# Kernel tuning notes

Measured on AMD Instinct MI355X. Metric: run time of the kernel, lower is better.

The kernel has to match this reference:

```python
"""Hybrid bidirectional encoder trunk: DEPTH post-norm (DeepNorm) layers, each with
a parallel-branch token mixer (short gated conv | GQA with qk-RMSNorm and 2-D axial
rotary | FNet-style grouped 2-D Fourier mixing) merged by per-channel sigmoid gates,
followed by a ConvGLU channel mixer. The same parameters serve two request groups.

Inputs:  x_prompt (BATCH, SEQ, D_MODEL), x_sample (DEC_BATCH, DEC_SEQ, D_MODEL),
         per-layer weights stacked on a leading DEPTH axis.
Outputs: (y_prompt (BATCH, SEQ, D_MODEL), y_sample (DEC_BATCH, DEC_SEQ, D_MODEL)).
"""
import jax, jax.numpy as jnp
from jax import lax

D_MODEL = 2048
BATCH = 1
SEQ = 8192
DEPTH = 4
DEC_BATCH = 1
DEC_SEQ = 16384

GRID_W = 64
D_CONV = 512
CONV_WIDTH = 3
N_HEADS = 8
N_KV_HEADS = 2
HEAD_DIM = 128
D_ATTN = N_HEADS * HEAD_DIM
D_KV = N_KV_HEADS * HEAD_DIM
Q_BLOCK = 128
ROPE_THETA = 10000.0
N_FOURIER_GROUPS = 4
FOURIER_GROUP = 128
D_FOURIER = N_FOURIER_GROUPS * FOURIER_GROUP
N_BRANCHES = 3
D_IN = 3 * D_CONV + D_ATTN + 2 * D_KV + D_FOURIER + N_BRANCHES * D_MODEL
D_FF = 5632
LN_EPS = 1e-5
QK_EPS = 1e-6
DEEPNORM_ALPHA = (2 * DEPTH) ** 0.25
DEEPNORM_BETA = (8 * DEPTH) ** -0.25


def _split_points():
    sizes = [D_CONV, D_CONV, D_CONV, D_ATTN, D_KV, D_KV, D_FOURIER]
    pts, acc = [], 0
    for s in sizes:
        acc += s
        pts.append(acc)
    return pts


def layer_norm(x, g, b):
    xf = x.astype(jnp.float32)
    mu = jnp.mean(xf, axis=-1, keepdims=True)
    xc = xf - mu
    var = jnp.mean(xc * xc, axis=-1, keepdims=True)
    y = xc * lax.rsqrt(var + LN_EPS) * g.astype(jnp.float32) + b.astype(jnp.float32)
    return y.astype(x.dtype)


def rms_norm(x, g):
    xf = x.astype(jnp.float32)
    y = xf * lax.rsqrt(jnp.mean(xf * xf, axis=-1, keepdims=True) + QK_EPS) * g.astype(jnp.float32)
    return y.astype(x.dtype)


def dwconv3(x, w):
    xp = jnp.pad(x, ((0, 0), (1, 1), (0, 0)))
    return xp[:, :-2] * w[0] + xp[:, 1:-1] * w[1] + xp[:, 2:] * w[2]


def axial_rope_tables(seq_len, dtype):
    rows = seq_len // GRID_W
    row = jnp.repeat(jnp.arange(rows, dtype=jnp.float32), GRID_W)
    col = jnp.tile(jnp.arange(GRID_W, dtype=jnp.float32), rows)
    half = HEAD_DIM // 2
    inv_freq = ROPE_THETA ** (-jnp.arange(0, half, 2, dtype=jnp.float32) / half)
    ang = jnp.stack([row[:, None] * inv_freq, col[:, None] * inv_freq], axis=1)
    ang = ang[:, None, :, None, :]
    return jnp.cos(ang).astype(dtype), jnp.sin(ang).astype(dtype)


def apply_axial_rope(x, cos, sin):
    shp = x.shape
    xr = x.reshape(shp[:-1] + (2, 2, HEAD_DIM // 4))
    rot = jnp.stack([-xr[..., 1, :], xr[..., 0, :]], axis=-2)
    return (xr * cos + rot * sin).reshape(shp)


def block_attention(q, k, v):
    b, s = q.shape[0], q.shape[1]
    n_blk = s // Q_BLOCK
    grp = N_HEADS // N_KV_HEADS
    qb = (q * (HEAD_DIM ** -0.5)).reshape(b, n_blk, Q_BLOCK, N_KV_HEADS, grp, HEAD_DIM)
    qb = qb.transpose(1, 0, 2, 3, 4, 5)

    def one_block(qblk):
        sc = jnp.einsum('bqkgd,bskd->bkgqs', qblk, k, preferred_element_type=jnp.float32)
        p = jax.nn.softmax(sc, axis=-1).astype(v.dtype)
        return jnp.einsum('bkgqs,bskd->bqkgd', p, v)

    ob = lax.map(one_block, qb)
    return ob.transpose(1, 0, 2, 3, 4, 5).reshape(b, s, D_ATTN)


def token_mixer(x, w_in, conv_w, q_gain, k_gain, w_conv_out, w_attn_out, w_fourier_out, w_o, cos, sin):
    b, s, _ = x.shape
    u = x @ w_in
    cb, cc, cx, q, k, v, f, g = jnp.split(u, _split_points(), axis=-1)
    y_a = (cb * dwconv3(cc * cx, conv_w)) @ w_conv_out
    q = apply_axial_rope(rms_norm(q.reshape(b, s, N_HEADS, HEAD_DIM), q_gain), cos, sin)
    k = apply_axial_rope(rms_norm(k.reshape(b, s, N_KV_HEADS, HEAD_DIM), k_gain), cos, sin)
    v = v.reshape(b, s, N_KV_HEADS, HEAD_DIM)
    y_b = block_attention(q, k, v) @ w_attn_out
    ff = f.reshape(b, s, N_FOURIER_GROUPS, FOURIER_GROUP).astype(jnp.float32)
    fr = jnp.fft.fft2(ff, axes=(1, 3), norm='ortho').real.astype(x.dtype).reshape(b, s, D_FOURIER)
    y_c = fr @ w_fourier_out
    gates = jax.nn.sigmoid(g.astype(jnp.float32)).astype(x.dtype).reshape(b, s, N_BRANCHES, D_MODEL)
    merged = gates[:, :, 0] * y_a + gates[:, :, 1] * y_b + gates[:, :, 2] * y_c
    return merged @ w_o


def channel_mixer(x, w_up, ffn_conv_w, w_down):
    hg, hv = jnp.split(x @ w_up, 2, axis=-1)
    h = jax.nn.silu(dwconv3(hg, ffn_conv_w)) * hv
    return h @ w_down


def trunk(x, w_in, conv_w, q_gain, k_gain, w_conv_out, w_attn_out, w_fourier_out, w_o,
          ln1_g, ln1_b, w_up, ffn_conv_w, w_down, ln2_g, ln2_b):
    cos, sin = axial_rope_tables(x.shape[1], x.dtype)
    for l in range(DEPTH):
        t = token_mixer(x, w_in[l], conv_w[l], q_gain[l], k_gain[l], w_conv_out[l],
                        w_attn_out[l], w_fourier_out[l], w_o[l], cos, sin)
        x = layer_norm(DEEPNORM_ALPHA * x + t, ln1_g[l], ln1_b[l])
        c = channel_mixer(x, w_up[l], ffn_conv_w[l], w_down[l])
        x = layer_norm(DEEPNORM_ALPHA * x + c, ln2_g[l], ln2_b[l])
    return x


def _normal(k, shape, scale):
    return jax.random.normal(k, shape, jnp.float32) * scale


def setup_inputs(seed: int = 0) -> dict:
    key = jax.random.key(seed)
    ks = jax.random.split(key, 20)
    L = DEPTH
    return {
        'x_prompt': _normal(ks[0], (BATCH, SEQ, D_MODEL), 1.0),
        'x_sample': _normal(ks[1], (DEC_BATCH, DEC_SEQ, D_MODEL), 1.0),
        'w_in': _normal(ks[2], (L, D_MODEL, D_IN), D_MODEL ** -0.5),
        'conv_w': _normal(ks[3], (L, CONV_WIDTH, D_CONV), CONV_WIDTH ** -0.5),
        'q_gain': 1.0 + _normal(ks[4], (L, HEAD_DIM), 0.02),
        'k_gain': 1.0 + _normal(ks[5], (L, HEAD_DIM), 0.02),
        'w_conv_out': _normal(ks[6], (L, D_CONV, D_MODEL), D_CONV ** -0.5),
        'w_attn_out': _normal(ks[7], (L, D_ATTN, D_MODEL), D_ATTN ** -0.5),
        'w_fourier_out': _normal(ks[8], (L, D_FOURIER, D_MODEL), D_FOURIER ** -0.5),
        'w_o': _normal(ks[9], (L, D_MODEL, D_MODEL), DEEPNORM_BETA * D_MODEL ** -0.5),
        'ln1_g': 1.0 + _normal(ks[10], (L, D_MODEL), 0.02),
        'ln1_b': _normal(ks[11], (L, D_MODEL), 0.02),
        'w_up': _normal(ks[12], (L, D_MODEL, 2 * D_FF), D_MODEL ** -0.5),
        'ffn_conv_w': _normal(ks[13], (L, CONV_WIDTH, D_FF), CONV_WIDTH ** -0.5),
        'w_down': _normal(ks[14], (L, D_FF, D_MODEL), DEEPNORM_BETA * D_FF ** -0.5),
        'ln2_g': 1.0 + _normal(ks[15], (L, D_MODEL), 0.02),
        'ln2_b': _normal(ks[16], (L, D_MODEL), 0.02),
    }


def reference(x_prompt, x_sample, w_in, conv_w, q_gain, k_gain, w_conv_out, w_attn_out,
              w_fourier_out, w_o, ln1_g, ln1_b, w_up, ffn_conv_w, w_down, ln2_g, ln2_b):
    y_prompt = trunk(x_prompt, w_in, conv_w, q_gain, k_gain, w_conv_out, w_attn_out,
                     w_fourier_out, w_o, ln1_g, ln1_b, w_up, ffn_conv_w, w_down, ln2_g, ln2_b)
    y_sample = trunk(x_sample, w_in, conv_w, q_gain, k_gain, w_conv_out, w_attn_out,
                     w_fourier_out, w_o, ln1_g, ln1_b, w_up, ffn_conv_w, w_down, ln2_g, ln2_b)
    return (y_prompt, y_sample)
```

## Files before the change

### kernel.hip

```cpp
#include <hip/hip_runtime.h>
#include <cstdio>
#include <cstdint>
#define MK_PER_PHASE_DEFAULT 0
namespace pg8 {
#define PG8_LAS __attribute__((address_space(3)))
typedef unsigned short bf16_t;
typedef short bf16x8 __attribute__((ext_vector_type(8)));
typedef float f32x4 __attribute__((ext_vector_type(4)));
typedef unsigned u32x4 __attribute__((ext_vector_type(4)));
constexpr int BM = 256, BK = 64, HALF = 128, HTB = HALF * BK * 2  , STAGE_BYTES = 8 * HTB, NXCD = 8, WGM = 8;

__host__ __device__ __forceinline__ int lds_byte(int r, int c) { const int st = (r >> 4) * 2 + (c >> 5), rr = r & 15, cc = c & 31, ob = rr * 64 + cc * 2; return st * 1024 + (ob ^ (((ob >> 9) & 1) << 5)); }
__host__ __device__ __forceinline__ void stage_rc(int b, int& R, int& C) { const int st = b / 1024, sb = b % 1024, swz = sb ^ (((sb >> 9) & 1) << 5); R = (st >> 1) * 16 + swz / 64; C = (st & 1) * 32 + (swz % 64) / 2; }
__host__ __device__ __forceinline__ int perm32(int rho) { const int n = rho >> 4, i = rho & 15; return 8 * (i >> 2) + 4 * n + (i & 3); }

struct Unit { int pm, pn; };
struct Gemm { const bf16_t* A; const bf16_t* Bt; int M, N, K; };

struct StaticOrder {
    int nM, nN, nwg, G, c;
    __host__ __device__ void init(int M, int N, int G_, int c_) { nM = M / BM; nN = N / BM; nwg = nM * nN; G = G_; c = c_; }
    __host__ __device__ bool next(int i, Unit& u) const {
        const long L = (long)i * G + c; if (L >= nwg) return false;
        int wgid = (int)L; { const int q = nwg / NXCD, r = nwg % NXCD, xcd = wgid % NXCD, off = wgid / NXCD; wgid = (xcd < r ? xcd * (q + 1) : r * (q + 1) + (xcd - r) * q) + off; }
        const int nig = WGM * nN, gid = wgid / nig, fm = gid * WGM, gsz = (nM - fm) < WGM ? (nM - fm) : WGM;
        u.pm = fm + ((wgid % nig) % gsz); u.pn = (wgid % nig) / gsz; return true;
    }
    __device__ __forceinline__ void a_ready(const Unit&) const {}
    __device__ __forceinline__ void done(const Unit&) const {}
};

__device__ __forceinline__ unsigned cvt_pk_bf16(float lo, float hi) { unsigned r; asm volatile("v_cvt_pk_bf16_f32 %0, %1, %2" : "=v"(r) : "v"(lo), "v"(hi)); return r; }
__device__ __forceinline__ float bf_lo(unsigned w) { return __builtin_bit_cast(float, w << 16); }
__device__ __forceinline__ float bf_hi(unsigned w) { return __builtin_bit_cast(float, w & 0xffff0000u); }
__device__ __forceinline__ float sigmoid_f(float v) { return __builtin_amdgcn_rcpf(1.0f + __builtin_amdgcn_exp2f(v * -1.4426950408889634f)); }

struct EpiU {
    static constexpr bool PERM = true, AFTER_DRAIN = false;
    bf16_t* O; int ldc; int gate_tile0;
    __device__ __forceinline__ void operator()(const f32x4 (&acc)[2][2][4][2], const Unit& u, int wr, int wc, int fr, int fq) const {
        const int row0 = u.pm * BM + wr * 64 + fr, col0 = u.pn * BM + wc * 32 + 8 * fq;
        const bool gate = u.pn >= gate_tile0;
#pragma unroll
        for (int ai = 0; ai < 2; ++ai)
#pragma unroll
            for (int m = 0; m < 4; ++m) { bf16_t* rowp = O + (size_t)(row0 + ai * HALF + m * 16) * ldc + col0;
#pragma unroll
                for (int bj = 0; bj < 2; ++bj) { f32x4 v0 = acc[ai][bj][m][0], v1 = acc[ai][bj][m][1];
                    if (gate) {
#pragma unroll
                        for (int j = 0; j < 4; ++j) { v0[j] = sigmoid_f(v0[j]); v1[j] = sigmoid_f(v1[j]); } }
                    u32x4 w; w.x = cvt_pk_bf16(v0[0], v0[1]); w.y = cvt_pk_bf16(v0[2], v0[3]); w.z = cvt_pk_bf16(v1[0], v1[1]); w.w = cvt_pk_bf16(v1[2], v1[3]);
                    *(u32x4*)(rowp + bj * HALF) = w; } }
    }
};
template <int MODE> struct EpiMerge {
    static constexpr bool PERM = true, AFTER_DRAIN = false;
    bf16_t* MG; int ldc; const bf16_t* G; int ldg;
    __device__ __forceinline__ void operator()(const f32x4 (&acc)[2][2][4][2], const Unit& u, int wr, int wc, int fr, int fq) const {
        const int row0 = u.pm * BM + wr * 64 + fr, col0 = u.pn * BM + wc * 32 + 8 * fq;
#pragma unroll
        for (int ai = 0; ai < 2; ++ai)
#pragma unroll
            for (int m = 0; m < 4; ++m) { const size_t row = (size_t)(row0 + ai * HALF + m * 16); bf16_t* rowp = MG + row * ldc + col0; const bf16_t* gp = G + row * ldg + col0;
#pragma unroll
                for (int bj = 0; bj < 2; ++bj) { const f32x4 a0 = acc[ai][bj][m][0], a1 = acc[ai][bj][m][1];
                    const u32x4 g = *(const u32x4*)(gp + bj * HALF);
                    float r[8] = {bf_lo(g.x) * a0[0], bf_hi(g.x) * a0[1], bf_lo(g.y) * a0[2], bf_hi(g.y) * a0[3], bf_lo(g.z) * a1[0], bf_hi(g.z) * a1[1], bf_lo(g.w) * a1[2], bf_hi(g.w) * a1[3]};
                    if (MODE) { const u32x4 p = *(const u32x4*)(rowp + bj * HALF);
                        r[0] += bf_lo(p.x); r[1] += bf_hi(p.x); r[2] += bf_lo(p.y); r[3] += bf_hi(p.y); r[4] += bf_lo(p.z); r[5] += bf_hi(p.z); r[6] += bf_lo(p.w); r[7] += bf_hi(p.w); }
                    u32x4 w; w.x = cvt_pk_bf16(r[0], r[1]); w.y = cvt_pk_bf16(r[2], r[3]); w.z = cvt_pk_bf16(r[4], r[5]); w.w = cvt_pk_bf16(r[6], r[7]);
                    *(u32x4*)(rowp + bj * HALF) = w; }
                asm volatile("" ::: "memory"); }
    }
};
struct EpiResid {
    static constexpr bool PERM = false, AFTER_DRAIN = false;
    const float* baseP; const float* baseS; int split_pm; float* out; int ldc; float alpha;
    __device__ __forceinline__ void operator()(const f32x4 (&acc)[2][2][4][2], const Unit& u, int wr, int wc, int fr, int fq) const {
        const int row0 = u.pm * BM + wr * 64 + fr, col0 = u.pn * BM + wc * 32 + 4 * fq;
        const float* base = (u.pm < split_pm) ? baseP : baseS;
#pragma unroll
        for (int ai = 0; ai < 2; ++ai)
#pragma unroll
            for (int m = 0; m < 4; ++m) { const size_t off = (size_t)(row0 + ai * HALF + m * 16) * ldc + col0;
#pragma unroll
                for (int bj = 0; bj < 2; ++bj)
#pragma unroll
                    for (int n = 0; n < 2; ++n) { const f32x4 b = *(const f32x4*)(base + off + bj * HALF + n * 16); *(f32x4*)(out + off + bj * HALF + n * 16) = b * alpha + acc[ai][bj][m][n]; }
                asm volatile("" ::: "memory"); }
    }
};

template <class Epi, class Sched, bool ALIGN_EPI = false, bool SP2 = false>
__device__ __forceinline__ void gemm_phase(PG8_LAS unsigned char* lds, const Gemm g, const Sched& S, const Epi& E) {
    int tid_l = threadIdx.x; asm volatile("" : "+v"(tid_l));
    const int tid = tid_l, wid = __builtin_amdgcn_readfirstlane(tid >> 6), lane = tid & 63, wr = wid >> 2, wc = wid & 3, fr = lane & 15, fq = lane >> 4;
    const int K = g.K, nt = K / BK;
    unsigned voffA[2], voffB[2];
#pragma unroll
    for (int i = 0; i < 2; ++i) { int R, C; stage_rc(tid * 16 + i * 8192, R, C); const int Rb = Epi::PERM ? ((R & ~31) + perm32(R & 31)) : R;
        voffA[i] = (unsigned)(R * K + C) * 2u; voffB[i] = (unsigned)(Rb * K + C) * 2u; }
    const size_t kstep = (size_t)(BK * 2);
    const size_t hstep = (size_t)HALF * K * 2;
    const size_t tstep = 2 * hstep;
    const unsigned ldsw = (unsigned)wid * 1024u;
    const int aoff = lds_byte(wr * 64 + fr, fq * 8), boff = lds_byte(wc * 32 + fr, fq * 8);
#define PG8_SA(b, h) (((b) * 2 + (h)) * HTB)
#define PG8_SB(b, h) ((4 + (b) * 2 + (h)) * HTB)
#define PG8_STAGE(bufoff, gbase, voff) do { _Pragma("unroll") for (int _i = 0; _i < 2; ++_i) \
        __builtin_amdgcn_global_load_lds((const unsigned*)((const char*)(gbase) + (voff)[_i]), (PG8_LAS unsigned*)(lds + (bufoff) + ldsw + _i * 8192), 16, 0, 0); } while (0)
#define PG8_LDA(dst, b, h) do { _Pragma("unroll") for (int m = 0; m < 4; ++m) _Pragma("unroll") for (int k = 0; k < 2; ++k) dst[m][k] = *(const PG8_LAS bf16x8*)(lds + PG8_SA(b, h) + aoff + m * 2048 + k * 1024); } while (0)
#define PG8_LDB(dst, b, h) do { _Pragma("unroll") for (int n = 0; n < 2; ++n) _Pragma("unroll") for (int k = 0; k < 2; ++k) dst[n][k] = *(const PG8_LAS bf16x8*)(lds + PG8_SB(b, h) + boff + n * 2048 + k * 1024); } while (0)
#define PG8_MMA(ai, bj, At, Bt) do { __builtin_amdgcn_s_setprio(1); _Pragma("unroll") for (int m = 0; m < 4; ++m) _Pragma("unroll") for (int n = 0; n < 2; ++n) _Pragma("unroll") for (int k = 0; k < 2; ++k) \
        acc[ai][bj][m][n] = __builtin_amdgcn_mfma_f32_16x16x32_bf16(Bt[n][k], At[m][k], acc[ai][bj][m][n], 0, 0, 0); __builtin_amdgcn_s_setprio(0); } while (0)
#define PG8_WAIT_V(n) asm volatile("s_waitcnt vmcnt(" #n ")" ::: "memory")
#define PG8_WAIT_L(n) asm volatile("s_waitcnt lgkmcnt(" #n ")" ::: "memory")
#define PG8_BAR __builtin_amdgcn_s_barrier()
#define PG8_SCHED __builtin_amdgcn_sched_barrier(0)
    Unit cur, nxt; int ui = 0;
    if (!S.next(0, cur)) return;
    f32x4 acc[2][2][4][2];
#pragma unroll
    for (int a = 0; a < 2; ++a)
#pragma unroll
        for (int b = 0; b < 2; ++b)
#pragma unroll
            for (int m = 0; m < 4; ++m)
#pragma unroll
                for (int n = 0; n < 2; ++n) acc[a][b][m][n] = (f32x4){0.f, 0.f, 0.f, 0.f};
    bf16x8 At[4][2], B0[2][2], B1[2][2];
    const char* cA = (const char*)g.A + (size_t)cur.pm * tstep; const char* cB = (const char*)g.Bt + (size_t)cur.pn * tstep;
    S.a_ready(cur);
    if constexpr (SP2) {
        PG8_STAGE(PG8_SB(0, 0), cB, voffB); PG8_STAGE(PG8_SB(0, 1), cB + hstep, voffB); PG8_STAGE(PG8_SA(0, 0), cA, voffA); PG8_STAGE(PG8_SA(0, 1), cA + hstep, voffA);
        if (wr == 1) PG8_BAR;
        PG8_WAIT_V(2); PG8_BAR;
        PG8_STAGE(PG8_SB(1, 0), cB + kstep, voffB); PG8_STAGE(PG8_SA(1, 0), cA + kstep, voffA); PG8_STAGE(PG8_SB(1, 1), cB + hstep + kstep, voffB);
        PG8_WAIT_V(6); PG8_BAR;
    } else {
        PG8_STAGE(PG8_SB(0, 0), cB, voffB); PG8_STAGE(PG8_SA(0, 0), cA, voffA); PG8_STAGE(PG8_SB(0, 1), cB + hstep, voffB); PG8_STAGE(PG8_SA(0, 1), cA + hstep, voffA);
        if (wr == 1) PG8_BAR;
        PG8_WAIT_V(4); PG8_BAR;
        PG8_STAGE(PG8_SB(1, 0), cB + kstep, voffB); PG8_STAGE(PG8_SA(1, 0), cA + kstep, voffA); PG8_STAGE(PG8_SB(1, 1), cB + hstep + kstep, voffB);
        PG8_WAIT_V(6); PG8_BAR;
    }
    for (;;) {
        const bool has_next = S.next(ui + 1, nxt);
        const char* nA = has_next ? (const char*)g.A + (size_t)nxt.pm * tstep : cA; const char* nB = has_next ? (const char*)g.Bt + (size_t)nxt.pn * tstep : cB;
        for (int t = 0; t < nt; t += 2) {
            const bool last = (t == nt - 2);
            const char* a1 = cA + (size_t)(t + 1) * kstep;
            const char* a2 = last ? nA : cA + (size_t)(t + 2) * kstep; const char* b2 = last ? nB : cB + (size_t)(t + 2) * kstep;
            const char* a3 = a2 + kstep; const char* b3 = b2 + kstep;
            if (last && has_next) S.a_ready(nxt);
            if constexpr (SP2) {
            PG8_LDB(B0, 0, 0); PG8_LDB(B1, 0, 1); PG8_SCHED; PG8_LDA(At, 0, 0); PG8_STAGE(PG8_SA(1, 1), a1 + hstep, voffA);
            PG8_WAIT_V(8); PG8_WAIT_L(0); PG8_BAR; PG8_MMA(0, 0, At, B0); PG8_MMA(0, 1, At, B1); PG8_BAR; PG8_SCHED;
            PG8_LDA(At, 0, 1); PG8_STAGE(PG8_SB(0, 0), b2, voffB); PG8_STAGE(PG8_SB(0, 1), b2 + hstep, voffB); PG8_STAGE(PG8_SA(0, 0), a2, voffA);
            PG8_WAIT_V(8); PG8_WAIT_L(0); PG8_BAR; PG8_MMA(1, 0, At, B0); PG8_MMA(1, 1, At, B1); PG8_BAR; PG8_SCHED;
            PG8_LDB(B0, 1, 0); PG8_LDB(B1, 1, 1); PG8_SCHED; PG8_LDA(At, 1, 0); PG8_STAGE(PG8_SA(0, 1), a2 + hstep, voffA);
            PG8_WAIT_V(8); PG8_WAIT_L(0); PG8_BAR; PG8_MMA(0, 0, At, B0); PG8_MMA(0, 1, At, B1); PG8_BAR; PG8_SCHED;
            PG8_LDA(At, 1, 1); PG8_STAGE(PG8_SB(1, 0), b3, voffB); PG8_STAGE(PG8_SB(1, 1), b3 + hstep, voffB); PG8_STAGE(PG8_SA(1, 0), a3, voffA);
            PG8_WAIT_V(8); PG8_WAIT_L(0); PG8_BAR; PG8_MMA(1, 0, At, B0); PG8_MMA(1, 1, At, B1); PG8_BAR; PG8_SCHED;
            } else {
            PG8_LDB(B0, 0, 0); PG8_SCHED; PG8_LDA(At, 0, 0); PG8_STAGE(PG8_SA(1, 1), a1 + hstep, voffA);
            PG8_WAIT_L(8); PG8_BAR; PG8_WAIT_L(0); PG8_MMA(0, 0, At, B0); PG8_BAR; PG8_SCHED;
            PG8_LDB(B1, 0, 1); PG8_STAGE(PG8_SB(0, 0), b2, voffB);
            PG8_BAR; PG8_WAIT_L(0); PG8_MMA(0, 1, At, B1); PG8_BAR;
            PG8_LDA(At, 0, 1); PG8_STAGE(PG8_SA(0, 0), a2, voffA);
            PG8_BAR; PG8_WAIT_L(0); PG8_MMA(1, 0, At, B0); PG8_BAR; PG8_SCHED;
            PG8_STAGE(PG8_SB(0, 1), b2 + hstep, voffB);
            PG8_WAIT_V(6); PG8_BAR; PG8_MMA(1, 1, At, B1); PG8_BAR;
            PG8_LDB(B0, 1, 0); PG8_SCHED; PG8_LDA(At, 1, 0); PG8_STAGE(PG8_SA(0, 1), a2 + hstep, voffA);
            PG8_WAIT_L(8); PG8_BAR; PG8_WAIT_L(0); PG8_MMA(0, 0, At, B0); PG8_BAR; PG8_SCHED;
            PG8_LDB(B1, 1, 1); PG8_STAGE(PG8_SB(1, 0), b3, voffB);
            PG8_BAR; PG8_WAIT_L(0); PG8_MMA(0, 1, At, B1); PG8_BAR;
            PG8_LDA(At, 1, 1); PG8_STAGE(PG8_SA(1, 0), a3, voffA);
            PG8_BAR; PG8_WAIT_L(0); PG8_MMA(1, 0, At, B0); PG8_BAR; PG8_SCHED;
            PG8_STAGE(PG8_SB(1, 1), b3 + hstep, voffB);
            PG8_WAIT_V(6); PG8_BAR; PG8_MMA(1, 1, At, B1); PG8_BAR;
            }
        }
        if constexpr (ALIGN_EPI) { if (wr == 0) PG8_BAR; }
        if constexpr (!Epi::AFTER_DRAIN) { E(acc, cur, wr, wc, fr, fq); S.done(cur); }
        if (!has_next) break;
#pragma unroll
        for (int a = 0; a < 2; ++a)
#pragma unroll
            for (int b = 0; b < 2; ++b)
#pragma unroll
                for (int m = 0; m < 4; ++m)
#pragma unroll
                    for (int n = 0; n < 2; ++n) acc[a][b][m][n] = (f32x4){0.f, 0.f, 0.f, 0.f};
        cur = nxt; cA = nA; cB = nB; ++ui;
        if constexpr (ALIGN_EPI) { if (wr == 1) PG8_BAR; }
    }
    PG8_WAIT_V(0);
    if constexpr (!ALIGN_EPI) { if (wr == 0) PG8_BAR; }
    PG8_BAR;
    if constexpr (Epi::AFTER_DRAIN) { E.fused(acc, cur, wr, wc, fr, fq, lds, wid, lane); S.done(cur); }
#undef PG8_SA
#undef PG8_SB
#undef PG8_STAGE
#undef PG8_LDA
#undef PG8_LDB
#undef PG8_MMA
#undef PG8_WAIT_V
#undef PG8_WAIT_L
#undef PG8_BAR
#undef PG8_SCHED
}
}

namespace att {
typedef unsigned short bf16;
constexpr int   D = 128, NW = 8, QBLK = 32, KVBLK = 64;
constexpr float SCALE = 0.088388347648318440f;
constexpr float THR = 8.f;
constexpr int LDQ = 1024, LDK = 256, LDO = 1024;
constexpr size_t SHM_V = KVBLK * D * 2, SHM_K = KVBLK * D * 2, SHM_ATTN = 2 * SHM_V + 2 * SHM_K + NW * 64 * 4;
using bf16x8 = __attribute__((ext_vector_type(8))) short;
using s16x4  = __attribute__((ext_vector_type(4))) short;
using f32x16 = __attribute__((ext_vector_type(16))) float;
using u32x4  = __attribute__((ext_vector_type(4))) unsigned;
#define KSWZ(row, colB) ((row) * 256 + ((colB) ^ (((row) & 7) << 4)))
#define SBAR() __builtin_amdgcn_sched_barrier(0)
__device__ __forceinline__ int crow(int r, int hi) { return (r & 3) + 8 * (r >> 2) + 4 * hi; }
__device__ __forceinline__ unsigned cvtpk(float lo, float hi) {
  unsigned r; asm volatile("v_cvt_pk_bf16_f32 %0, %1, %2" : "=v"(r) : "v"(lo), "v"(hi)); return r;
}
__device__ __forceinline__ bf16x8 ld8(const bf16* p) { return *reinterpret_cast<const bf16x8*>(p); }

__device__ __forceinline__ void partialSM(f32x16& p0, f32x16& p1, float& m_reg, float& mn, float& alpha) {
  constexpr float C = SCALE * 1.4426950408889634f;
  float pmax = p0[0]; for (int r = 1; r < 16; ++r) pmax = fmaxf(pmax, p0[r]); for (int r = 0; r < 16; ++r) pmax = fmaxf(pmax, p1[r]);
  { auto rr = __builtin_amdgcn_permlane32_swap(__float_as_uint(pmax), __float_as_uint(pmax), false, false);
    pmax = fmaxf(__uint_as_float(rr[0]), __uint_as_float(rr[1])); }
  if (__builtin_expect(__all(pmax - m_reg <= THR / SCALE), 1)) { mn = m_reg; alpha = 1.f; }
  else { mn = fmaxf(m_reg, pmax); alpha = __builtin_amdgcn_exp2f((m_reg - mn) * C); m_reg = mn; }
  float mnC = -mn * C;
  for (int r = 0; r < 16; ++r) p0[r] = fmaf(p0[r], C, mnC); for (int r = 0; r < 16; ++r) p1[r] = fmaf(p1[r], C, mnC);
  for (int r = 0; r < 16; ++r) p0[r] = __builtin_amdgcn_exp2f(p0[r]);
}
__device__ __forceinline__ void finishSM(f32x16& p0, f32x16& p1, float alpha, float& l_reg, bf16x8& pa0, bf16x8& pa1, bf16x8& pa2, bf16x8& pa3) {
  for (int r = 0; r < 16; ++r) p1[r] = __builtin_amdgcn_exp2f(p1[r]);
  float ps = 0; for (int r = 0; r < 16; ++r) ps += p0[r]; for (int r = 0; r < 16; ++r) ps += p1[r];
  { auto rr = __builtin_amdgcn_permlane32_swap(__float_as_uint(ps), __float_as_uint(ps), false, false);
    ps = __uint_as_float(rr[0]) + __uint_as_float(rr[1]); }
  l_reg = l_reg * alpha + ps;
#define PK4(P, BASE, OUT) do { unsigned a0 = cvtpk(P[BASE + 0], P[BASE + 1]), a1 = cvtpk(P[BASE + 2], P[BASE + 3]);   \
    unsigned b0 = cvtpk(P[BASE + 4], P[BASE + 5]), b1 = cvtpk(P[BASE + 6], P[BASE + 7]);                              \
    auto r0 = __builtin_amdgcn_permlane32_swap(a0, b0, false, false); auto r1 = __builtin_amdgcn_permlane32_swap(a1, b1, false, false); \
    u32x4 w = {r0[0], r1[0], r0[1], r1[1]}; OUT = *reinterpret_cast<bf16x8*>(&w); } while (0)
  PK4(p0, 0, pa0); PK4(p0, 8, pa1); PK4(p1, 0, pa2); PK4(p1, 8, pa3);
#undef PK4
}
__device__ __forceinline__ void qkt(f32x16& p0, f32x16& p1, const bf16* Ks, const bf16x8* qr, int r32, int hi) {
  p0 = f32x16{}; p1 = f32x16{};
  for (int d0 = 0; d0 < 8; ++d0) { int cb = (d0 * 16 + hi * 8) * 2;
    bf16x8 b0 = *reinterpret_cast<const bf16x8*>((const char*)Ks + KSWZ(r32, cb));
    bf16x8 b1 = *reinterpret_cast<const bf16x8*>((const char*)Ks + KSWZ(32 + r32, cb));
    p0 = __builtin_amdgcn_mfma_f32_32x32x16_bf16(b0, qr[d0], p0, 0, 0, 0);
    p1 = __builtin_amdgcn_mfma_f32_32x32x16_bf16(b1, qr[d0], p1, 0, 0, 0); }
}
__device__ __forceinline__ int v_st(int k, int c) { const int kk = (k & ~0xC) | ((k & 4) << 1) | ((k & 8) >> 1); return ((kk >> 3) * 4 + (c >> 5)) * 512 + ((kk & 7) * 32 + (c & 31)) * 2; }
__device__ __forceinline__ int v_rd_base(int lane) { return ((lane & 3) << 3) | (((lane >> 2) & 3) << 6) | (((lane >> 4) & 1) << 5) | (((lane >> 5) & 1) << 8); }
constexpr int v_rd_off(int d0, int ks, int half) { return d0 * 512 + ks * 4096 + half * 2048; }
template <int OFF> __device__ __forceinline__ s16x4 tr_read(int vb) {
  s16x4 r; asm volatile("ds_read_b64_tr_b16 %0, %1 offset:%2" : "=&v"(r) : "v"(vb), "i"(OFF) : "memory"); return r;
}
template <int D0> __device__ __forceinline__ void pv_one(f32x16& od, int vb, bf16x8 pa0, bf16x8 pa1, bf16x8 pa2, bf16x8 pa3) {
  const s16x4 l0 = tr_read<v_rd_off(D0, 0, 0)>(vb), h0 = tr_read<v_rd_off(D0, 0, 1)>(vb), l1 = tr_read<v_rd_off(D0, 1, 0)>(vb), h1 = tr_read<v_rd_off(D0, 1, 1)>(vb);
  const s16x4 l2 = tr_read<v_rd_off(D0, 2, 0)>(vb), h2 = tr_read<v_rd_off(D0, 2, 1)>(vb), l3 = tr_read<v_rd_off(D0, 3, 0)>(vb), h3 = tr_read<v_rd_off(D0, 3, 1)>(vb);
  asm volatile("s_waitcnt lgkmcnt(0)" ::: "memory"); SBAR();
#define PK(L, H) (bf16x8){L[0], L[1], L[2], L[3], H[0], H[1], H[2], H[3]}
  od = __builtin_amdgcn_mfma_f32_32x32x16_bf16(pa0, PK(l0, h0), od, 0, 0, 0);
  od = __builtin_amdgcn_mfma_f32_32x32x16_bf16(pa1, PK(l1, h1), od, 0, 0, 0);
  od = __builtin_amdgcn_mfma_f32_32x32x16_bf16(pa2, PK(l2, h2), od, 0, 0, 0);
  od = __builtin_amdgcn_mfma_f32_32x32x16_bf16(pa3, PK(l3, h3), od, 0, 0, 0);
#undef PK
}
__device__ __forceinline__ void pv_d0(f32x16* o, int vb, bf16x8 pa0, bf16x8 pa1, bf16x8 pa2, bf16x8 pa3) {
  pv_one<0>(o[0], vb, pa0, pa1, pa2, pa3); pv_one<1>(o[1], vb, pa0, pa1, pa2, pa3); pv_one<2>(o[2], vb, pa0, pa1, pa2, pa3); pv_one<3>(o[3], vb, pa0, pa1, pa2, pa3);
// ... 411 lines not shown
    }
#pragma unroll
    for (int jt = 0; jt < 4; ++jt)
#pragma unroll
        for (int r = 0; r < 16; ++r) { const int k2 = 32 * jt + crow16(r, hi);
            ZC[(size_t)(base + k1 + N1 * k2) * 1024 + jh * 512 + col0 + r32] = (bf16)f2bf(acc[jt][r]); }
}
__device__ __forceinline__ void fourier_b(Frame& F) {
    LANEIDS(F); PHASE_BASES(F);
    for (int task = gw; task < 6144; task += F.NGW) {
        const int jh = task & 1, tk = task >> 1;
        if (tk < 2048) fourier_b_task(F, lane, SP, 128, tk >> 4, (tk & 15) * 32, jh);
        else { const int tt = tk - 2048; fourier_b_task(F, lane, 0, 64, tt >> 4, (tt & 15) * 32, jh); }
    }
}

__device__ __forceinline__ void attention_phase(Frame& F, unsigned char* lds_generic) {
    PHASE_BASES(F);
    const bf16* QR = (const bf16*)(ws + WS_QR); const bf16* KR = (const bf16*)(ws + WS_KR); const bf16* VR = (const bf16*)(ws + WS_VR); bf16* ATT = (bf16*)(ws + WS_ATT);
    for (int ui = (int)blockIdx.x; ui < 768; ui += F.G) {
        int base, S, head, qb;
        if (ui < 512) { const int cc = ui & 255, rnd = ui >> 8; head = cc & 7; qb = 2 * (cc >> 3) + rnd; base = SP; S = SS; }
        else { const int cc = ui - 512; head = cc & 7; qb = cc >> 3; base = 0; S = SP; }
        const size_t qoff = (size_t)(base + qb * 256) * D_ATTN + head * 128, koff = (size_t)base * D_KV + (head >> 2) * 128;
        att::attn_dense_body(QR + qoff, KR + koff, VR + koff, ATT + qoff, S, (char*)lds_generic + RING_OFF);
        __syncthreads();
    }
}

__device__ __forceinline__ void ln_rows(Frame& F, int gi, int bi, int l, bool wb) {
    LANEIDS(F); PHASE_BASES(F);
    bf16* XB = (bf16*)(ws + WS_XB);
    const float* g = KIN(gi) + l * DM; const float* b = KIN(bi) + l * DM;
    f32x4 gv[8], bv[8];
#pragma unroll
    for (int j = 0; j < 8; ++j) { gv[j] = *((const GAS f32x4*)g + lane + 64 * j); bv[j] = *((const GAS f32x4*)b + lane + 64 * j); }
    for (int row = gw; row < M; row += F.NGW) {
        GAS f32x4* xr = (GAS f32x4*)(F.X + (size_t)row * DM) + lane;
        f32x4 v[8]; float s = 0.f;
#pragma unroll
        for (int j = 0; j < 8; ++j) { v[j] = xr[64 * j]; s += (v[j].x + v[j].y) + (v[j].z + v[j].w); }
        const float mean = wave_sum(s) * (1.f / DM); float s2 = 0.f;
#pragma unroll
        for (int j = 0; j < 8; ++j) { v[j] = v[j] - mean; s2 += (v[j].x * v[j].x + v[j].y * v[j].y) + (v[j].z * v[j].z + v[j].w * v[j].w); }
        const float rstd = 1.f / sqrtf(wave_sum(s2) * (1.f / DM) + LN_EPS);
        GAS v2u* o8 = (GAS v2u*)(XB + (size_t)row * DM) + lane;
#pragma unroll
        for (int j = 0; j < 8; ++j) { const f32x4 y = v[j] * rstd * gv[j] + bv[j]; xr[64 * j] = y;
            if (wb) { v2u w; w.x = pk2(y.x, y.y); w.y = pk2(y.z, y.w); o8[64 * j] = w; } }
    }
}

__device__ __forceinline__ void e2_rows(Frame& F, int l) {
    LANEIDS(F); PHASE_BASES(F);
    const bf16* H = (const bf16*)(ws + WS_H); bf16* HH = (bf16*)(ws + WS_HH);
    const float* cw = KIN(13) + (size_t)l * 3 * D_FF;
    for (int task = gw; task < 11 * (M / 16); task += F.NGW) {
        const int cb = task % 11, chunk = task / 11, c8 = cb * 512 + lane * 8;
        float w0[8], w1[8], w2[8];
#pragma unroll
        for (int e = 0; e < 8; ++e) { w0[e] = cw[c8 + e]; w1[e] = cw[D_FF + c8 + e]; w2[e] = cw[2 * D_FF + c8 + e]; }
#pragma unroll 4
        for (int i = 0; i < 16; ++i) {
            const int row = chunk * 16 + i, t = seq_pos(row), sl = seq_len(row);
            const bf16* hr = H + (size_t)row * (2 * D_FF) + c8;
            const v4u g1 = *(const GAS v4u*)hr, hv = *(const GAS v4u*)(hr + D_FF);
            v4u g0 = {0u, 0u, 0u, 0u}, g2 = g0;
            if (t > 0) g0 = *(const GAS v4u*)(hr - 2 * D_FF);
            if (t + 1 < sl) g2 = *(const GAS v4u*)(hr + 2 * D_FF);
            float a0[8], a1[8], a2[8], v[8], o[8];
            unpack8(g0, a0); unpack8(g1, a1); unpack8(g2, a2); unpack8(hv, v);
#pragma unroll
            for (int e = 0; e < 8; ++e) { const float c = w0[e] * a0[e] + w1[e] * a1[e] + w2[e] * a2[e];
                o[e] = c * __builtin_amdgcn_rcpf(1.0f + __builtin_amdgcn_exp2f(c * -1.4426950408889634f)) * v[e]; }
            *(GAS v4u*)(HH + (size_t)row * D_FF + c8) = pack8(o);
        }
    }
}

#ifndef EN_MASK
#define EN_MASK 0xFFFF
#endif
#define EN(b) ((EN_MASK >> (b)) & 1)
constexpr int PH_PER_LAYER = 10, N_PHASES = 1 + DEPTH * PH_PER_LAYER;
__global__ void __launch_bounds__(NWAVES * 64, 2) mk_fwd(Args args) {
    extern __shared__ __attribute__((aligned(16))) unsigned char lds[];
    Frame F;
    F.lds = (LAS unsigned char*)lds;
    F.MISC = (volatile LAS unsigned*)(F.lds + MISC_OFF);
    F.G = gridDim.x; { const int bx = blockIdx.x; F.vcu = (F.G % 8 == 0) ? (bx % 8) * (F.G / 8) + bx / 8 : bx; }
    F.NGW = F.G * NWAVES;
    F.kp = (const __attribute__((address_space(4))) unsigned long long*)__builtin_amdgcn_kernarg_segment_ptr();
    F.X = args.out; F.ws = args.ws;
    F.ctl = (gu32*)(args.ws + WS_CTL);
    for (int u = threadIdx.x; u < (LDS_BYTES - LDSCTL_OFF) / 4; u += NWAVES * 64) ((LAS unsigned*)(F.lds + LDSCTL_OFF))[u] = 0u;
    __syncthreads();
    XcdBarrier bar; bar.bar = (unsigned*)(F.ctl + CW_BAR); bar.x = 0; bar.st = nullptr;
    const int lo = args.ph_lo, hi = args.ph_hi;
    if (hi - lo > 1) bar = xcd_barrier_post((unsigned*)(F.ctl + CW_BAR), F.MISC + 8);
#define IN(k) (lo <= (k) && (k) < hi)
#define SEAM(k) do { if (IN(k) && IN((k) + 1)) xcd_barrier(bar); } while (0)

    if (EN(10) && IN(0)) { prologue_tables(F); convert_weights(F, 0); }
    SEAM(0);

    for (int l = 0; l < DEPTH; ++l) {
        const int pb = 1 + l * PH_PER_LAYER;
        if (EN(0) && IN(pb + 0)) { PHASE_BASES(F); bf16* const XB = (bf16*)(ws + WS_XB); bf16* const U = (bf16*)(ws + WS_U);
            pg8::Gemm g{XB, (const bf16*)(ws + WS_WIN), M, D_IN, DM}; pg8::StaticOrder S; S.init(M, D_IN, F.G, (int)blockIdx.x);
            pg8::EpiU E{U, D_IN, C_G / 256};
            pg8::gemm_phase<pg8::EpiU, pg8::StaticOrder, true, true>(F.lds + RING_OFF, g, S, E);
        }
        SEAM(pb + 0);
        if (EN(1) && IN(pb + 1)) { e1_rows(F, l); fourier_a(F); }
        SEAM(pb + 1);
        if (EN(2) && IN(pb + 2)) { if (EN(14)) fourier_b(F); if (EN(15)) attention_phase(F, lds); }
        SEAM(pb + 2);
        if (EN(3) && IN(pb + 3)) { PHASE_BASES(F); bf16* const U = (bf16*)(ws + WS_U);
            bf16* MG = (bf16*)(ws + WS_MG);
            pg8::StaticOrder S; S.init(M, DM, F.G, (int)blockIdx.x);
            if (EN(11)) { pg8::Gemm g{(const bf16*)(ws + WS_AIN), (const bf16*)(ws + WS_WCO), M, DM, D_CONV}; pg8::EpiMerge<0> E{MG, DM, U + C_G, D_IN};
              pg8::gemm_phase<pg8::EpiMerge<0>, pg8::StaticOrder, true, true>(F.lds + RING_OFF, g, S, E); }
            if (EN(12)) { pg8::Gemm g{(const bf16*)(ws + WS_ATT), (const bf16*)(ws + WS_WAO), M, DM, D_ATTN}; pg8::EpiMerge<1> E{MG, DM, U + C_G + DM, D_IN};
              pg8::gemm_phase<pg8::EpiMerge<1>, pg8::StaticOrder, true, true>(F.lds + RING_OFF, g, S, E); }
            if (EN(13)) { pg8::Gemm g{(const bf16*)(ws + WS_ZC), (const bf16*)(ws + WS_WFO), M, DM, 1024}; pg8::EpiMerge<1> E{MG, DM, U + C_G + 2 * DM, D_IN};
              pg8::gemm_phase<pg8::EpiMerge<1>, pg8::StaticOrder, true, true>(F.lds + RING_OFF, g, S, E); }
        }
        SEAM(pb + 3);
        if (EN(4) && IN(pb + 4)) { PHASE_BASES(F);
            pg8::Gemm g{(const bf16*)(ws + WS_MG), (const bf16*)(ws + WS_WO), M, DM, DM}; pg8::StaticOrder S; S.init(M, DM, F.G, (int)blockIdx.x);
            const float* bP = l == 0 ? KIN(0) : F.X; const float* bS = l == 0 ? KIN(1) - (size_t)SP * DM : F.X;
            pg8::EpiResid E{bP, bS, SP / 256, F.X, DM, DN_ALPHA};
            pg8::gemm_phase<pg8::EpiResid, pg8::StaticOrder, true, true>(F.lds + RING_OFF, g, S, E);
        }
        SEAM(pb + 4);
        if (EN(5) && IN(pb + 5)) ln_rows(F, 10, 11, l, true);
        SEAM(pb + 5);
        if (EN(6) && IN(pb + 6)) { PHASE_BASES(F); bf16* const XB = (bf16*)(ws + WS_XB);
            pg8::Gemm g{XB, (const bf16*)(ws + WS_WUP), M, 2 * D_FF, DM}; pg8::StaticOrder S; S.init(M, 2 * D_FF, F.G, (int)blockIdx.x);
            pg8::EpiU E{(bf16*)(ws + WS_H), 2 * D_FF, 1 << 30};
            pg8::gemm_phase<pg8::EpiU, pg8::StaticOrder, true, true>(F.lds + RING_OFF, g, S, E);
        }
        SEAM(pb + 6);
        if (EN(7) && IN(pb + 7)) e2_rows(F, l);
        SEAM(pb + 7);
        if (EN(8) && IN(pb + 8)) { PHASE_BASES(F);
            pg8::Gemm g{(const bf16*)(ws + WS_HH), (const bf16*)(ws + WS_WDN), M, DM, D_FF}; pg8::StaticOrder S; S.init(M, DM, F.G, (int)blockIdx.x);
            pg8::EpiResid E{F.X, F.X, SP / 256, F.X, DM, DN_ALPHA};
            pg8::gemm_phase<pg8::EpiResid, pg8::StaticOrder, true, true>(F.lds + RING_OFF, g, S, E);
        }
        SEAM(pb + 8);
        if (EN(9) && IN(pb + 9)) { ln_rows(F, 15, 16, l, l + 1 < DEPTH); if (l + 1 < DEPTH) convert_weights(F, l + 1); }
        SEAM(pb + 9);
    }
#undef IN
#undef SEAM
}

extern "C" void kernel_launch(void* const* d_in, const int* in_sizes, int n_in, void* d_out, int out_size, void* d_ws, size_t ws_size, hipStream_t stream) {
    static int grid = 0;
    if (grid == 0) {
        if (n_in != 17 || in_sizes[0] != SP * DM || in_sizes[1] != SS * DM || out_size != M * DM || ws_size < WS_END) {
            fprintf(stderr, "kernel_launch: shape mismatch (n_in %d, in0 %d, in1 %d, out %d, ws %zu; need ws >= %zu); nothing launched\n", n_in, n_in > 0 ? in_sizes[0] : -1, n_in > 1 ? in_sizes[1] : -1, out_size, ws_size, (size_t)WS_END); grid = -1; return; }
        int dev = 0, cus = 0, per_cu = 0;
        if (hipGetDevice(&dev) != hipSuccess || hipDeviceGetAttribute(&cus, hipDeviceAttributeMultiprocessorCount, dev) != hipSuccess) { fprintf(stderr, "kernel_launch: device query failed\n"); grid = -1; return; }
        if (hipFuncSetAttribute((const void*)mk_fwd, hipFuncAttributeMaxDynamicSharedMemorySize, LDS_BYTES) != hipSuccess) { fprintf(stderr, "kernel_launch: hipFuncSetAttribute failed\n"); grid = -1; return; }
        if (hipOccupancyMaxActiveBlocksPerMultiprocessor(&per_cu, (const void*)mk_fwd, NWAVES * 64, LDS_BYTES) != hipSuccess || per_cu < 1)
            fprintf(stderr, "kernel_launch: note: occupancy query reports %d workgroups per CU\n", per_cu);
        (void)hipGetLastError();
        grid = cus;
    }
    if (grid < 0) return;
    if (hipMemsetAsync((char*)d_ws + WS_CTL, 0, CTL_ZERO_BYTES, stream) != hipSuccess) { fprintf(stderr, "kernel_launch: memset failed\n"); return; }
    Args a{};
    for (int i = 0; i < 17; ++i) a.in[i] = (const float*)d_in[i];
    a.out = (float*)d_out; a.ws = (unsigned char*)d_ws;
#if MK_PER_PHASE
    for (int p = 0; p < N_PHASES; ++p) { a.ph_lo = p; a.ph_hi = p + 1; hipLaunchKernelGGL(mk_fwd, dim3(grid), dim3(NWAVES * 64), LDS_BYTES, stream, a); }
#else
    a.ph_lo = 0; a.ph_hi = N_PHASES; hipLaunchKernelGGL(mk_fwd, dim3(grid), dim3(NWAVES * 64), LDS_BYTES, stream, a);
#endif
    const hipError_t le = hipPeekAtLastError();
    if (le != hipSuccess) fprintf(stderr, "kernel_launch: launch failed: %s\n", hipGetErrorName(le));
}
```

Measured before the change: 19.39 ms.

## Fuse three gated branch-output GEMMs into one segmented GEMM with register accumulation

The conv, attention and Fourier output projections are merged into a single segmented GEMM. The accumulator stays in registers across the three K segments. Between segments it is rescaled by the ratio of the current and next branch gates, and the last gate is applied in the final epilogue. This removes two read-modify-write passes over the merged buffer and two separate GEMM prologues and drains. In exchange it reads the gates more often, clamps gates to avoid division by zero, and may change rounding slightly. It also adds inactive DUP_MASK and PROBE_DUP_STORE probes that duplicate work for timing experiments.

Result: no change. 19.21 ms (-0.9%).

```diff
diff --git a/kernel.hip b/kernel.hip
--- a/kernel.hip
+++ b/kernel.hip
@@ -2,6 +2,7 @@
 #include <cstdio>
 #include <cstdint>
 #define MK_PER_PHASE_DEFAULT 0
+#define DUP_MASK 0
 namespace pg8 {
 #define PG8_LAS __attribute__((address_space(3)))
 typedef unsigned short bf16_t;
@@ -51,7 +52,11 @@
 #pragma unroll
                         for (int j = 0; j < 4; ++j) { v0[j] = sigmoid_f(v0[j]); v1[j] = sigmoid_f(v1[j]); } }
                     u32x4 w; w.x = cvt_pk_bf16(v0[0], v0[1]); w.y = cvt_pk_bf16(v0[2], v0[3]); w.z = cvt_pk_bf16(v1[0], v1[1]); w.w = cvt_pk_bf16(v1[2], v1[3]);
-                    *(u32x4*)(rowp + bj * HALF) = w; } }
+                    *(u32x4*)(rowp + bj * HALF) = w;
+#if defined(PROBE_DUP_STORE)
+                    asm volatile("" : "+v"(w) :: "memory"); *(u32x4*)(rowp + bj * HALF) = w;
+#endif
+                    } }
     }
 };
 template <int MODE> struct EpiMerge {
@@ -200,6 +205,145 @@
     if constexpr (!ALIGN_EPI) { if (wr == 0) PG8_BAR; }
     PG8_BAR;
     if constexpr (Epi::AFTER_DRAIN) { E.fused(acc, cur, wr, wc, fr, fq, lds, wid, lane); S.done(cur); }
+#undef PG8_SA
+#undef PG8_SB
+#undef PG8_STAGE
+#undef PG8_LDA
+#undef PG8_LDB
+#undef PG8_MMA
+#undef PG8_WAIT_V
+#undef PG8_WAIT_L
+#undef PG8_BAR
+#undef PG8_SCHED
+}
+
+struct GemmSeg { const bf16_t* A[3]; const bf16_t* Bt[3]; int K[3]; int M, N; };
+struct EpiMergeSeg {
+    static constexpr bool PERM = true;
+    bf16_t* MG; int ldc; const bf16_t* G; int ldg; int gstride;
+    static __device__ __forceinline__ float cl(float g) { return fmaxf(g, 1e-30f); }
+    __device__ __forceinline__ void mid(f32x4 (&acc)[2][2][4][2], const Unit& u, int seg, int wr, int wc, int fr, int fq) const {
+        const int row0 = u.pm * BM + wr * 64 + fr, col0 = u.pn * BM + wc * 32 + 8 * fq;
+#pragma unroll
+        for (int ai = 0; ai < 2; ++ai)
+#pragma unroll
+            for (int m = 0; m < 4; ++m) { const bf16_t* gp = G + (size_t)(row0 + ai * HALF + m * 16) * ldg + seg * gstride + col0;
+#pragma unroll
+                for (int bj = 0; bj < 2; ++bj) { const u32x4 a = *(const u32x4*)(gp + bj * HALF), b = *(const u32x4*)(gp + gstride + bj * HALF);
+                    f32x4 r0, r1;
+                    r0[0] = cl(bf_lo(a.x)) * __builtin_amdgcn_rcpf(cl(bf_lo(b.x))); r0[1] = cl(bf_hi(a.x)) * __builtin_amdgcn_rcpf(cl(bf_hi(b.x)));
+                    r0[2] = cl(bf_lo(a.y)) * __builtin_amdgcn_rcpf(cl(bf_lo(b.y))); r0[3] = cl(bf_hi(a.y)) * __builtin_amdgcn_rcpf(cl(bf_hi(b.y)));
+                    r1[0] = cl(bf_lo(a.z)) * __builtin_amdgcn_rcpf(cl(bf_lo(b.z))); r1[1] = cl(bf_hi(a.z)) * __builtin_amdgcn_rcpf(cl(bf_hi(b.z)));
+                    r1[2] = cl(bf_lo(a.w)) * __builtin_amdgcn_rcpf(cl(bf_lo(b.w))); r1[3] = cl(bf_hi(a.w)) * __builtin_amdgcn_rcpf(cl(bf_hi(b.w)));
+                    acc[ai][bj][m][0] *= r0; acc[ai][bj][m][1] *= r1; }
+                asm volatile("" ::: "memory"); }
+    }
+    __device__ __forceinline__ void fin(const f32x4 (&acc)[2][2][4][2], const Unit& u, int seg, int wr, int wc, int fr, int fq) const {
+        const int row0 = u.pm * BM + wr * 64 + fr, col0 = u.pn * BM + wc * 32 + 8 * fq;
+#pragma unroll
+        for (int ai = 0; ai < 2; ++ai)
+#pragma unroll
+            for (int m = 0; m < 4; ++m) { const size_t row = (size_t)(row0 + ai * HALF + m * 16); const bf16_t* gp = G + row * ldg + seg * gstride + col0; bf16_t* rowp = MG + row * ldc + col0;
+#pragma unroll
+                for (int bj = 0; bj < 2; ++bj) { const u32x4 a = *(const u32x4*)(gp + bj * HALF); const f32x4 v0 = acc[ai][bj][m][0], v1 = acc[ai][bj][m][1];
+                    u32x4 w; w.x = cvt_pk_bf16(v0[0] * cl(bf_lo(a.x)), v0[1] * cl(bf_hi(a.x))); w.y = cvt_pk_bf16(v0[2] * cl(bf_lo(a.y)), v0[3] * cl(bf_hi(a.y)));
+                    w.z = cvt_pk_bf16(v1[0] * cl(bf_lo(a.z)), v1[1] * cl(bf_hi(a.z))); w.w = cvt_pk_bf16(v1[2] * cl(bf_lo(a.w)), v1[3] * cl(bf_hi(a.w)));
+                    *(u32x4*)(rowp + bj * HALF) = w; }
+                asm volatile("" ::: "memory"); }
+    }
+};
+template <class Epi, class Sched, int NSEG>
+__device__ __forceinline__ void gemm_phase_seg(PG8_LAS unsigned char* lds, const GemmSeg g, const Sched& S, const Epi& E) {
+    int tid_l = threadIdx.x; asm volatile("" : "+v"(tid_l));
+    const int tid = tid_l, wid = __builtin_amdgcn_readfirstlane(tid >> 6), lane = tid & 63, wr = wid >> 2, wc = wid & 3, fr = lane & 15, fq = lane >> 4;
+    int sRA[2], sRB[2], sC[2];
+#pragma unroll
+    for (int i = 0; i < 2; ++i) { int R, C; stage_rc(tid * 16 + i * 8192, R, C); sRA[i] = R; sRB[i] = Epi::PERM ? ((R & ~31) + perm32(R & 31)) : R; sC[i] = C; }
+    unsigned vAc[2], vBc[2], vAn[2], vBn[2];
+#define PG8_VOFF(K_, vA_, vB_) do { _Pragma("unroll") for (int _i = 0; _i < 2; ++_i) { vA_[_i] = (unsigned)(sRA[_i] * (K_) + sC[_i]) * 2u; vB_[_i] = (unsigned)(sRB[_i] * (K_) + sC[_i]) * 2u; } } while (0)
+    const size_t kstep = (size_t)(BK * 2);
+    const unsigned ldsw = (unsigned)wid * 1024u;
+    const int aoff = lds_byte(wr * 64 + fr, fq * 8), boff = lds_byte(wc * 32 + fr, fq * 8);
+#define PG8_SA(b, h) (((b) * 2 + (h)) * HTB)
+#define PG8_SB(b, h) ((4 + (b) * 2 + (h)) * HTB)
+#define PG8_STAGE(bufoff, gbase, voff) do { _Pragma("unroll") for (int _i = 0; _i < 2; ++_i) \
+        __builtin_amdgcn_global_load_lds((const unsigned*)((const char*)(gbase) + (voff)[_i]), (PG8_LAS unsigned*)(lds + (bufoff) + ldsw + _i * 8192), 16, 0, 0); } while (0)
+#define PG8_LDA(dst, b, h) do { _Pragma("unroll") for (int m = 0; m < 4; ++m) _Pragma("unroll") for (int k = 0; k < 2; ++k) dst[m][k] = *(const PG8_LAS bf16x8*)(lds + PG8_SA(b, h) + aoff + m * 2048 + k * 1024); } while (0)
+#define PG8_LDB(dst, b, h) do { _Pragma("unroll") for (int n = 0; n < 2; ++n) _Pragma("unroll") for (int k = 0; k < 2; ++k) dst[n][k] = *(const PG8_LAS bf16x8*)(lds + PG8_SB(b, h) + boff + n * 2048 + k * 1024); } while (0)
+#define PG8_MMA(ai, bj, At, Bt) do { __builtin_amdgcn_s_setprio(1); _Pragma("unroll") for (int m = 0; m < 4; ++m) _Pragma("unroll") for (int n = 0; n < 2; ++n) _Pragma("unroll") for (int k = 0; k < 2; ++k) \
+        acc[ai][bj][m][n] = __builtin_amdgcn_mfma_f32_16x16x32_bf16(Bt[n][k], At[m][k], acc[ai][bj][m][n], 0, 0, 0); __builtin_amdgcn_s_setprio(0); } while (0)
+#define PG8_WAIT_V(n) asm volatile("s_waitcnt vmcnt(" #n ")" ::: "memory")
+#define PG8_WAIT_L(n) asm volatile("s_waitcnt lgkmcnt(" #n ")" ::: "memory")
+#define PG8_BAR __builtin_amdgcn_s_barrier()
+#define PG8_SCHED __builtin_amdgcn_sched_barrier(0)
+    Unit cur, nxt; int ui = 0, seg = 0;
+    if (!S.next(0, cur)) return;
+    f32x4 acc[2][2][4][2];
+#pragma unroll
+    for (int a = 0; a < 2; ++a)
+#pragma unroll
+        for (int b = 0; b < 2; ++b)
+#pragma unroll
+            for (int m = 0; m < 4; ++m)
+#pragma unroll
+                for (int n = 0; n < 2; ++n) acc[a][b][m][n] = (f32x4){0.f, 0.f, 0.f, 0.f};
+    bf16x8 At[4][2], B0[2][2], B1[2][2];
+    int K = g.K[0], nt = K / BK; size_t hstep = (size_t)HALF * K * 2;
+    const char* cA = (const char*)g.A[0] + (size_t)cur.pm * 2 * hstep; const char* cB = (const char*)g.Bt[0] + (size_t)cur.pn * 2 * hstep;
+    PG8_VOFF(K, vAc, vBc);
+    PG8_STAGE(PG8_SB(0, 0), cB, vBc); PG8_STAGE(PG8_SB(0, 1), cB + hstep, vBc); PG8_STAGE(PG8_SA(0, 0), cA, vAc); PG8_STAGE(PG8_SA(0, 1), cA + hstep, vAc);
+    if (wr == 1) PG8_BAR;
+    PG8_WAIT_V(2); PG8_BAR;
+    PG8_STAGE(PG8_SB(1, 0), cB + kstep, vBc); PG8_STAGE(PG8_SA(1, 0), cA + kstep, vAc); PG8_STAGE(PG8_SB(1, 1), cB + hstep + kstep, vBc);
+    PG8_WAIT_V(6); PG8_BAR;
+    for (;;) {
+        const bool last_seg = (seg == NSEG - 1);
+        bool has_next_unit = false; if (last_seg) has_next_unit = S.next(ui + 1, nxt);
+        const bool has_next = !last_seg || has_next_unit;
+        const int nseg = last_seg ? 0 : seg + 1;
+        int Kn = K; size_t hstep_n = hstep; const char* nA = cA; const char* nB = cB;
+        vAn[0] = vAc[0]; vAn[1] = vAc[1]; vBn[0] = vBc[0]; vBn[1] = vBc[1];
+        if (has_next) { const bf16_t* segA = nseg == 0 ? g.A[0] : (nseg == 1 ? g.A[1] : g.A[2]); const bf16_t* segB = nseg == 0 ? g.Bt[0] : (nseg == 1 ? g.Bt[1] : g.Bt[2]);
+            Kn = nseg == 0 ? g.K[0] : (nseg == 1 ? g.K[1] : g.K[2]); hstep_n = (size_t)HALF * Kn * 2; const int npm = last_seg ? nxt.pm : cur.pm, npn = last_seg ? nxt.pn : cur.pn;
+            nA = (const char*)segA + (size_t)npm * 2 * hstep_n; nB = (const char*)segB + (size_t)npn * 2 * hstep_n; PG8_VOFF(Kn, vAn, vBn); }
+        for (int t = 0; t < nt; t += 2) {
+            const bool last = (t == nt - 2);
+            const char* a1 = cA + (size_t)(t + 1) * kstep;
+            const char* a2 = last ? nA : cA + (size_t)(t + 2) * kstep; const char* b2 = last ? nB : cB + (size_t)(t + 2) * kstep;
+            const char* a3 = a2 + kstep; const char* b3 = b2 + kstep;
+            const size_t hs2 = last ? hstep_n : hstep;
+            unsigned vA2[2], vB2[2];
+#pragma unroll
+            for (int i = 0; i < 2; ++i) { vA2[i] = last ? vAn[i] : vAc[i]; vB2[i] = last ? vBn[i] : vBc[i]; }
+            PG8_LDB(B0, 0, 0); PG8_LDB(B1, 0, 1); PG8_SCHED; PG8_LDA(At, 0, 0); PG8_STAGE(PG8_SA(1, 1), a1 + hstep, vAc);
+            PG8_WAIT_V(8); PG8_WAIT_L(0); PG8_BAR; PG8_MMA(0, 0, At, B0); PG8_MMA(0, 1, At, B1); PG8_BAR; PG8_SCHED;
+            PG8_LDA(At, 0, 1); PG8_STAGE(PG8_SB(0, 0), b2, vB2); PG8_STAGE(PG8_SB(0, 1), b2 + hs2, vB2); PG8_STAGE(PG8_SA(0, 0), a2, vA2);
+            PG8_WAIT_V(8); PG8_WAIT_L(0); PG8_BAR; PG8_MMA(1, 0, At, B0); PG8_MMA(1, 1, At, B1); PG8_BAR; PG8_SCHED;
+            PG8_LDB(B0, 1, 0); PG8_LDB(B1, 1, 1); PG8_SCHED; PG8_LDA(At, 1, 0); PG8_STAGE(PG8_SA(0, 1), a2 + hs2, vA2);
+            PG8_WAIT_V(8); PG8_WAIT_L(0); PG8_BAR; PG8_MMA(0, 0, At, B0); PG8_MMA(0, 1, At, B1); PG8_BAR; PG8_SCHED;
+            PG8_LDA(At, 1, 1); PG8_STAGE(PG8_SB(1, 0), b3, vB2); PG8_STAGE(PG8_SB(1, 1), b3 + hs2, vB2); PG8_STAGE(PG8_SA(1, 0), a3, vA2);
+            PG8_WAIT_V(8); PG8_WAIT_L(0); PG8_BAR; PG8_MMA(1, 0, At, B0); PG8_MMA(1, 1, At, B1); PG8_BAR; PG8_SCHED;
+        }
+        if (wr == 0) PG8_BAR;
+        if (last_seg) E.fin(acc, cur, seg, wr, wc, fr, fq); else E.mid(acc, cur, seg, wr, wc, fr, fq);
+        if (!has_next) break;
+        if (last_seg) {
+#pragma unroll
+            for (int a = 0; a < 2; ++a)
+#pragma unroll
+                for (int b = 0; b < 2; ++b)
+#pragma unroll
+                    for (int m = 0; m < 4; ++m)
+#pragma unroll
+                        for (int n = 0; n < 2; ++n) acc[a][b][m][n] = (f32x4){0.f, 0.f, 0.f, 0.f};
+            cur = nxt; ++ui; }
+        seg = nseg; K = Kn; nt = K / BK; hstep = hstep_n; cA = nA; cB = nB;
+        vAc[0] = vAn[0]; vAc[1] = vAn[1]; vBc[0] = vBn[0]; vBc[1] = vBn[1];
+        if (wr == 1) PG8_BAR;
+    }
+    PG8_WAIT_V(0);
+    PG8_BAR;
+#undef PG8_VOFF
 #undef PG8_SA
 #undef PG8_SB
 #undef PG8_STAGE
@@ -777,6 +921,10 @@
 #define EN_MASK 0xFFFF
 #endif
 #define EN(b) ((EN_MASK >> (b)) & 1)
+#ifndef DUP_MASK
+#define DUP_MASK 0
+#endif
+#define DUP(b) ((DUP_MASK >> (b)) & 1)
 constexpr int PH_PER_LAYER = 10, N_PHASES = 1 + DEPTH * PH_PER_LAYER;
 __global__ void __launch_bounds__(NWAVES * 64, 2) mk_fwd(Args args) {
     extern __shared__ __attribute__((aligned(16))) unsigned char lds[];
@@ -796,7 +944,7 @@
 #define IN(k) (lo <= (k) && (k) < hi)
 #define SEAM(k) do { if (IN(k) && IN((k) + 1)) xcd_barrier(bar); } while (0)
 
-    if (EN(10) && IN(0)) { prologue_tables(F); convert_weights(F, 0); }
+    if (EN(10) && IN(0)) { prologue_tables(F); convert_weights(F, 0); if (DUP(9)) convert_weights(F, 0); }
     SEAM(0);
 
     for (int l = 0; l < DEPTH; ++l) {
@@ -807,19 +955,16 @@
             pg8::gemm_phase<pg8::EpiU, pg8::StaticOrder, true, true>(F.lds + RING_OFF, g, S, E);
         }
         SEAM(pb + 0);
-        if (EN(1) && IN(pb + 1)) { e1_rows(F, l); fourier_a(F); }
+        if (EN(1) && IN(pb + 1)) { e1_rows(F, l); fourier_a(F); if (DUP(1)) { e1_rows(F, l); fourier_a(F); } }
         SEAM(pb + 1);
-        if (EN(2) && IN(pb + 2)) { if (EN(14)) fourier_b(F); if (EN(15)) attention_phase(F, lds); }
+        if (EN(2) && IN(pb + 2)) { if (EN(14)) fourier_b(F); if (DUP(14)) fourier_b(F); if (EN(15)) attention_phase(F, lds); if (DUP(15)) attention_phase(F, lds); }
         SEAM(pb + 2);
         if (EN(3) && IN(pb + 3)) { PHASE_BASES(F); bf16* const U = (bf16*)(ws + WS_U);
             bf16* MG = (bf16*)(ws + WS_MG);
             pg8::StaticOrder S; S.init(M, DM, F.G, (int)blockIdx.x);
-            if (EN(11)) { pg8::Gemm g{(const bf16*)(ws + WS_AIN), (const bf16*)(ws + WS_WCO), M, DM, D_CONV}; pg8::EpiMerge<0> E{MG, DM, U + C_G, D_IN};
-              pg8::gemm_phase<pg8::EpiMerge<0>, pg8::StaticOrder, true, true>(F.lds + RING_OFF, g, S, E); }
-            if (EN(12)) { pg8::Gemm g{(const bf16*)(ws + WS_ATT), (const bf16*)(ws + WS_WAO), M, DM, D_ATTN}; pg8::EpiMerge<1> E{MG, DM, U + C_G + DM, D_IN};
-              pg8::gemm_phase<pg8::EpiMerge<1>, pg8::StaticOrder, true, true>(F.lds + RING_OFF, g, S, E); }
-            if (EN(13)) { pg8::Gemm g{(const bf16*)(ws + WS_ZC), (const bf16*)(ws + WS_WFO), M, DM, 1024}; pg8::EpiMerge<1> E{MG, DM, U + C_G + 2 * DM, D_IN};
-              pg8::gemm_phase<pg8::EpiMerge<1>, pg8::StaticOrder, true, true>(F.lds + RING_OFF, g, S, E); }
+            pg8::GemmSeg g{{(const bf16*)(ws + WS_AIN), (const bf16*)(ws + WS_ATT), (const bf16*)(ws + WS_ZC)}, {(const bf16*)(ws + WS_WCO), (const bf16*)(ws + WS_WAO), (const bf16*)(ws + WS_WFO)}, {D_CONV, D_ATTN, 1024}, M, DM};
+            pg8::EpiMergeSeg E{MG, DM, U + C_G, D_IN, DM};
+            pg8::gemm_phase_seg<pg8::EpiMergeSeg, pg8::StaticOrder, 3>(F.lds + RING_OFF, g, S, E);
         }
         SEAM(pb + 3);
         if (EN(4) && IN(pb + 4)) { PHASE_BASES(F);
@@ -837,7 +982,7 @@
             pg8::gemm_phase<pg8::EpiU, pg8::StaticOrder, true, true>(F.lds + RING_OFF, g, S, E);
         }
         SEAM(pb + 6);
-        if (EN(7) && IN(pb + 7)) e2_rows(F, l);
+        if (EN(7) && IN(pb + 7)) { e2_rows(F, l); if (DUP(7)) e2_rows(F, l); }
         SEAM(pb + 7);
         if (EN(8) && IN(pb + 8)) { PHASE_BASES(F);
             pg8::Gemm g{(const bf16*)(ws + WS_HH), (const bf16*)(ws + WS_WDN), M, DM, D_FF}; pg8::StaticOrder S; S.init(M, DM, F.G, (int)blockIdx.x);
@@ -845,7 +990,7 @@
             pg8::gemm_phase<pg8::EpiResid, pg8::StaticOrder, true, true>(F.lds + RING_OFF, g, S, E);
         }
         SEAM(pb + 8);
-        if (EN(9) && IN(pb + 9)) { ln_rows(F, 15, 16, l, l + 1 < DEPTH); if (l + 1 < DEPTH) convert_weights(F, l + 1); }
+        if (EN(9) && IN(pb + 9)) { ln_rows(F, 15, 16, l, l + 1 < DEPTH); if (l + 1 < DEPTH) { convert_weights(F, l + 1); if (DUP(9)) convert_weights(F, l + 1); } }
         SEAM(pb + 9);
     }
 #undef IN
```
